# Performance work log

Measured on AMD Instinct MI355X. Metric: run time of the kernel, lower is better.

The kernel has to match this reference:

```python
"""Hybrid streaming-encoder residual block (Hymba-style parallel head groups).

Input  x: (BATCH, SEQ, D_MODEL) float32.
Output y: (BATCH, SEQ, D_MODEL).

Per layer (Conformer macaron layout, pre-RMSNorm everywhere):
  h = h + 1/2 * SwiGLU_1(RMSNorm(h))
  h = h + W_out[ norm(FoX heads) || norm(gated short-conv channels) ]   (one combined input projection)
  h = h + 1/2 * SwiGLU_2(RMSNorm(h))
  h = RMSNorm(h)
N_META learned meta tokens are prepended before the first layer and dropped at the end.
All mixers are strictly causal per frame (forgetting attention: s <= t; depthwise conv: left-padded),
which implies chunk-causality for chunks of CHUNK frames; meta tokens lead every sequence.
"""
import jax, jax.numpy as jnp
from jax import lax
import numpy as np

D_MODEL = 1024
BATCH = 4
SEQ = 8192
DEPTH = 1

N_META = 16
D_MIX = D_MODEL
D_ATTN = D_MIX // 2
D_CONV = D_MIX - D_ATTN
ATTN_HEADS = 8
HEAD_DIM = D_ATTN // ATTN_HEADS
CONV_WIDTH = 3
D_FF = 2816
Q_BLOCK = 128
EPS = 1e-6
MIX_IN_SIZES = (D_ATTN, D_ATTN, D_ATTN, ATTN_HEADS, D_CONV, D_CONV, D_CONV)
MIX_IN_WIDTH = sum(MIX_IN_SIZES)
MIX_IN_SPLITS = tuple(int(s) for s in np.cumsum(MIX_IN_SIZES)[:-1])


def rmsnorm(x, g):
    xf = x.astype(jnp.float32)
    y = xf * lax.rsqrt(jnp.mean(xf * xf, axis=-1, keepdims=True) + EPS)
    return (y * g.astype(jnp.float32)).astype(x.dtype)


def swiglu(h, w_in, w_out):
    gate, up = jnp.split(h @ w_in, 2, axis=-1)
    return (jax.nn.silu(gate) * up) @ w_out


def forgetting_attention(q, k, v, f_logit, b_forget, q_norm, k_norm):
    """FoX: softmax(q.k/sqrt(d) + F[t] - F[s]) over s <= t, F = cumsum log sigmoid(forget logits).
    q, k, v: (b, l, D_ATTN); f_logit: (b, l, H). Returns (b, l, D_ATTN)."""
    b, l, _ = q.shape
    q = rmsnorm(q.reshape(b, l, ATTN_HEADS, HEAD_DIM), q_norm)
    k = rmsnorm(k.reshape(b, l, ATTN_HEADS, HEAD_DIM), k_norm)
    v = v.reshape(b, l, ATTN_HEADS, HEAD_DIM)
    log_f = jax.nn.log_sigmoid((f_logit + b_forget).astype(jnp.float32))
    cum = jnp.cumsum(log_f, axis=1)
    lp = -(-l // Q_BLOCK) * Q_BLOCK
    pad = lp - l
    nb = lp // Q_BLOCK
    pad4 = ((0, 0), (0, pad), (0, 0), (0, 0))
    qh = jnp.pad(q, pad4).transpose(0, 2, 1, 3).astype(jnp.float32)
    kh = jnp.pad(k, pad4).transpose(0, 2, 1, 3).astype(jnp.float32)
    vh = jnp.pad(v, pad4).transpose(0, 2, 1, 3)
    cum_h = jnp.pad(cum, ((0, 0), (0, pad), (0, 0))).transpose(0, 2, 1)
    q_blocks = qh.reshape(b, ATTN_HEADS, nb, Q_BLOCK, HEAD_DIM).transpose(2, 0, 1, 3, 4)
    cq_blocks = cum_h.reshape(b, ATTN_HEADS, nb, Q_BLOCK).transpose(2, 0, 1, 3)
    kpos = jnp.arange(lp)
    scale = HEAD_DIM ** -0.5

    def one_block(args):
        qb, cqb, blk = args
        s = jnp.einsum('bhqd,bhkd->bhqk', qb, kh) * scale \
            + cqb[..., :, None] - cum_h[..., None, :]
        qpos = blk * Q_BLOCK + jnp.arange(Q_BLOCK)
        s = jnp.where(kpos[None, :] <= qpos[:, None], s, -jnp.inf)
        p = jax.nn.softmax(s, axis=-1)
        return jnp.einsum('bhqk,bhkd->bhqd', p.astype(vh.dtype), vh)

    o = lax.map(one_block, (q_blocks, cq_blocks, jnp.arange(nb)))
    o = o.transpose(1, 0, 3, 2, 4).reshape(b, lp, D_ATTN)[:, :l]
    return o.astype(q.dtype)


def gated_short_conv(gate_b, gate_c, u, conv_w):
    """y = B * causal_depthwise_conv3(C * u); inputs (b, l, D_CONV), conv_w (CONV_WIDTH, D_CONV)."""
    z = gate_c * u
    l = z.shape[1]
    zp = jnp.pad(z, ((0, 0), (CONV_WIDTH - 1, 0), (0, 0)))
    y = sum(zp[:, i:i + l] * conv_w[i] for i in range(CONV_WIDTH))
    return gate_b * y


def token_mixing(h, w_mix_in, b_forget, q_norm, k_norm, conv_w, attn_out_norm, conv_out_norm, w_mix_out):
    proj = h @ w_mix_in
    q, k, v, f_logit, gate_b, gate_c, u = jnp.split(proj, MIX_IN_SPLITS, axis=-1)
    o_attn = forgetting_attention(q, k, v, f_logit, b_forget, q_norm, k_norm)
    o_conv = gated_short_conv(gate_b, gate_c, u, conv_w)
    merged = jnp.concatenate([rmsnorm(o_attn, attn_out_norm), rmsnorm(o_conv, conv_out_norm)], axis=-1)
    return merged @ w_mix_out


def setup_inputs(seed: int = 0) -> dict:
    key = jax.random.key(seed)
    ks = jax.random.split(key, 20)
    f32 = jnp.float32
    nrm = lambda k, shape, s: jax.random.normal(k, shape, f32) * s
    gain = lambda k, shape: 1.0 + 0.02 * jax.random.normal(k, shape, f32)
    L = DEPTH
    return {
        "x": jax.random.normal(ks[0], (BATCH, SEQ, D_MODEL), f32),
        "meta_tokens": nrm(ks[1], (N_META, D_MODEL), 1.0),
        "ffn1_norm": gain(ks[2], (L, D_MODEL)),
        "ffn1_w_in": nrm(ks[3], (L, D_MODEL, 2 * D_FF), D_MODEL ** -0.5),
        "ffn1_w_out": nrm(ks[4], (L, D_FF, D_MODEL), D_FF ** -0.5),
        "mix_norm": gain(ks[5], (L, D_MODEL)),
        "w_mix_in": nrm(ks[6], (L, D_MODEL, MIX_IN_WIDTH), D_MODEL ** -0.5),
        "b_forget": nrm(ks[7], (L, ATTN_HEADS), 0.1),
        "q_norm": gain(ks[8], (L, HEAD_DIM)),
        "k_norm": gain(ks[9], (L, HEAD_DIM)),
        "conv_w": nrm(ks[10], (L, CONV_WIDTH, D_CONV), CONV_WIDTH ** -0.5),
        "attn_out_norm": gain(ks[11], (L, D_ATTN)),
        "conv_out_norm": gain(ks[12], (L, D_CONV)),
        "w_mix_out": nrm(ks[13], (L, D_MIX, D_MODEL), D_MIX ** -0.5),
        "ffn2_norm": gain(ks[14], (L, D_MODEL)),
        "ffn2_w_in": nrm(ks[15], (L, D_MODEL, 2 * D_FF), D_MODEL ** -0.5),
        "ffn2_w_out": nrm(ks[16], (L, D_FF, D_MODEL), D_FF ** -0.5),
        "final_norm": gain(ks[17], (L, D_MODEL)),
    }


def reference(x, meta_tokens, ffn1_norm, ffn1_w_in, ffn1_w_out, mix_norm, w_mix_in, b_forget,
              q_norm, k_norm, conv_w, attn_out_norm, conv_out_norm, w_mix_out,
              ffn2_norm, ffn2_w_in, ffn2_w_out, final_norm):
    b = x.shape[0]
    meta = jnp.broadcast_to(meta_tokens[None].astype(x.dtype), (b, N_META, D_MODEL))
    h = jnp.concatenate([meta, x], axis=1)
    for i in range(DEPTH):
        h = h + 0.5 * swiglu(rmsnorm(h, ffn1_norm[i]), ffn1_w_in[i], ffn1_w_out[i])
        h = h + token_mixing(rmsnorm(h, mix_norm[i]), w_mix_in[i], b_forget[i], q_norm[i], k_norm[i],
                             conv_w[i], attn_out_norm[i], conv_out_norm[i], w_mix_out[i])
        h = h + 0.5 * swiglu(rmsnorm(h, ffn2_norm[i]), ffn2_w_in[i], ffn2_w_out[i])
        h = rmsnorm(h, final_norm[i])
    return h[:, N_META:]
```

## Files before the change

### kernel.hip

```cpp
#include <hip/hip_runtime.h>
#include <hip/hip_cooperative_groups.h>
#include <cstdio>
#include <cstdint>
#include <cmath>
namespace cg = cooperative_groups;
namespace pg8 {
#define PG8_LAS __attribute__((address_space(3)))
typedef unsigned short bf16_t;
typedef short bf16x8 __attribute__((ext_vector_type(8)));
typedef float f32x4 __attribute__((ext_vector_type(4)));
typedef unsigned u32x4 __attribute__((ext_vector_type(4)));
constexpr int BM = 256, BK = 64, HALF = 128, HTB = HALF * BK * 2  , STAGE_BYTES = 8 * HTB, NXCD = 8, WGM = 8;

__host__ __device__ __forceinline__ int lds_byte(int r, int c) { const int st = (r >> 4) * 2 + (c >> 5), rr = r & 15, cc = c & 31, ob = rr * 64 + cc * 2; return st * 1024 + (ob ^ (((ob >> 9) & 1) << 5)); }
__host__ __device__ __forceinline__ void stage_rc(int b, int& R, int& C) { const int st = b / 1024, sb = b % 1024, swz = sb ^ (((sb >> 9) & 1) << 5); R = (st >> 1) * 16 + swz / 64; C = (st & 1) * 32 + (swz % 64) / 2; }
__host__ __device__ __forceinline__ int perm32(int rho) { const int n = rho >> 4, i = rho & 15; return 8 * (i >> 2) + 4 * n + (i & 3); }

struct Unit { int pm, pn; };
struct Gemm { const bf16_t* A; const bf16_t* Bt; int M, N, K; };

struct StaticOrder {
    int nM, nN, nwg, G, c;
    __host__ __device__ void init(int M, int N, int G_, int c_) { nM = M / BM; nN = N / BM; nwg = nM * nN; G = G_; c = c_; }
    __host__ __device__ bool next(int i, Unit& u) const {
        const long L = (long)i * G + c; if (L >= nwg) return false;
        int wgid = (int)L; { const int q = nwg / NXCD, r = nwg % NXCD, xcd = wgid % NXCD, off = wgid / NXCD; wgid = (xcd < r ? xcd * (q + 1) : r * (q + 1) + (xcd - r) * q) + off; }
        const int nig = WGM * nN, gid = wgid / nig, fm = gid * WGM, gsz = (nM - fm) < WGM ? (nM - fm) : WGM;
        u.pm = fm + ((wgid % nig) % gsz); u.pn = (wgid % nig) / gsz; return true;
    }
    __device__ __forceinline__ void a_ready(const Unit&) const {}
    __device__ __forceinline__ void done(const Unit&) const {}
};

__device__ __forceinline__ unsigned cvt_pk_bf16(float lo, float hi) { unsigned r; asm volatile("v_cvt_pk_bf16_f32 %0, %1, %2" : "=v"(r) : "v"(lo), "v"(hi)); return r; }
typedef float f32x2 __attribute__((ext_vector_type(2)));
template <class Epi, class Sched, bool ALIGN_EPI = false, bool SP2 = false>
__device__ __forceinline__ void gemm_phase(PG8_LAS unsigned char* lds, const Gemm g, const Sched& S, const Epi& E, const int wid) {
    int z_ = 0; asm volatile("" : "+v"(z_)); const int lane_ = __builtin_amdgcn_mbcnt_hi(~0u, __builtin_amdgcn_mbcnt_lo(~0u, z_));
    const int lane = lane_, tid = wid * 64 + lane, wr = wid >> 2, wc = wid & 3, fr = lane & 15, fq = lane >> 4;
    const int K = g.K, nt = K / BK;
    unsigned voffA[2], voffB[2];
#pragma unroll
    for (int i = 0; i < 2; ++i) { int R, C; stage_rc(tid * 16 + i * 8192, R, C); const int Rb = Epi::PERM ? ((R & ~31) + perm32(R & 31)) : R;
        voffA[i] = (unsigned)(R * K + C) * 2u; voffB[i] = (unsigned)(Rb * K + C) * 2u; }
    const size_t kstep = (size_t)(BK * 2);
    const size_t hstep = (size_t)HALF * K * 2;
    const size_t tstep = 2 * hstep;
    const unsigned ldsw = (unsigned)wid * 1024u;
    const int aoff = lds_byte(wr * 64 + fr, fq * 8), boff = lds_byte(wc * 32 + fr, fq * 8);
#define PG8_SA(b, h) (((b) * 2 + (h)) * HTB)
#define PG8_SB(b, h) ((4 + (b) * 2 + (h)) * HTB)
#define PG8_STAGE(bufoff, gbase, voff) do { _Pragma("unroll") for (int _i = 0; _i < 2; ++_i) \
        __builtin_amdgcn_global_load_lds((const unsigned*)((const char*)(gbase) + (voff)[_i]), (PG8_LAS unsigned*)(lds + (bufoff) + ldsw + _i * 8192), 16, 0, 0); } while (0)
#define PG8_LDA(dst, b, h) do { _Pragma("unroll") for (int m = 0; m < 4; ++m) _Pragma("unroll") for (int k = 0; k < 2; ++k) dst[m][k] = *(const PG8_LAS bf16x8*)(lds + PG8_SA(b, h) + aoff + m * 2048 + k * 1024); } while (0)
#define PG8_LDB(dst, b, h) do { _Pragma("unroll") for (int n = 0; n < 2; ++n) _Pragma("unroll") for (int k = 0; k < 2; ++k) dst[n][k] = *(const PG8_LAS bf16x8*)(lds + PG8_SB(b, h) + boff + n * 2048 + k * 1024); } while (0)
#define PG8_MMA(ai, bj, At, Bt) do { __builtin_amdgcn_s_setprio(1); _Pragma("unroll") for (int m = 0; m < 4; ++m) _Pragma("unroll") for (int n = 0; n < 2; ++n) _Pragma("unroll") for (int k = 0; k < 2; ++k) \
        acc[ai][bj][m][n] = __builtin_amdgcn_mfma_f32_16x16x32_bf16(Bt[n][k], At[m][k], acc[ai][bj][m][n], 0, 0, 0); __builtin_amdgcn_s_setprio(0); } while (0)
#define PG8_WAIT_V(n) asm volatile("s_waitcnt vmcnt(" #n ")" ::: "memory")
#define PG8_WAIT_L(n) asm volatile("s_waitcnt lgkmcnt(" #n ")" ::: "memory")
#define PG8_BAR __builtin_amdgcn_s_barrier()
#define PG8_SCHED __builtin_amdgcn_sched_barrier(0)
    Unit cur, nxt; int ui = 0;
    if (!S.next(0, cur)) return;
    f32x4 acc[2][2][4][2];
#pragma unroll
    for (int a = 0; a < 2; ++a)
#pragma unroll
        for (int b = 0; b < 2; ++b)
#pragma unroll
            for (int m = 0; m < 4; ++m)
#pragma unroll
                for (int n = 0; n < 2; ++n) acc[a][b][m][n] = (f32x4){0.f, 0.f, 0.f, 0.f};
    bf16x8 At[4][2], B0[2][2], B1[2][2];
    const char* cA = (const char*)g.A + (size_t)cur.pm * tstep; const char* cB = (const char*)g.Bt + (size_t)cur.pn * tstep;
    S.a_ready(cur);
    if constexpr (SP2) {
        PG8_STAGE(PG8_SB(0, 0), cB, voffB); PG8_STAGE(PG8_SB(0, 1), cB + hstep, voffB); PG8_STAGE(PG8_SA(0, 0), cA, voffA); PG8_STAGE(PG8_SA(0, 1), cA + hstep, voffA);
        if (wr == 1) PG8_BAR;
        PG8_WAIT_V(2); PG8_BAR;
        PG8_STAGE(PG8_SB(1, 0), cB + kstep, voffB); PG8_STAGE(PG8_SA(1, 0), cA + kstep, voffA); PG8_STAGE(PG8_SB(1, 1), cB + hstep + kstep, voffB);
        PG8_WAIT_V(6); PG8_BAR;
    } else {
        PG8_STAGE(PG8_SB(0, 0), cB, voffB); PG8_STAGE(PG8_SA(0, 0), cA, voffA); PG8_STAGE(PG8_SB(0, 1), cB + hstep, voffB); PG8_STAGE(PG8_SA(0, 1), cA + hstep, voffA);
        if (wr == 1) PG8_BAR;
        PG8_WAIT_V(4); PG8_BAR;
        PG8_STAGE(PG8_SB(1, 0), cB + kstep, voffB); PG8_STAGE(PG8_SA(1, 0), cA + kstep, voffA); PG8_STAGE(PG8_SB(1, 1), cB + hstep + kstep, voffB);
        PG8_WAIT_V(6); PG8_BAR;
    }
    for (;;) {
        const bool has_next = S.next(ui + 1, nxt);
        const char* nA = has_next ? (const char*)g.A + (size_t)nxt.pm * tstep : cA; const char* nB = has_next ? (const char*)g.Bt + (size_t)nxt.pn * tstep : cB;
        for (int t = 0; t < nt; t += 2) {
            const bool last = (t == nt - 2);
            const char* a1 = cA + (size_t)(t + 1) * kstep;
            const char* a2 = last ? nA : cA + (size_t)(t + 2) * kstep; const char* b2 = last ? nB : cB + (size_t)(t + 2) * kstep;
            const char* a3 = a2 + kstep; const char* b3 = b2 + kstep;
            if (last && has_next) S.a_ready(nxt);
            if constexpr (SP2) {
            PG8_LDB(B0, 0, 0); PG8_LDB(B1, 0, 1); PG8_SCHED; PG8_LDA(At, 0, 0); PG8_STAGE(PG8_SA(1, 1), a1 + hstep, voffA);
            PG8_WAIT_V(8); PG8_WAIT_L(0); PG8_BAR; PG8_MMA(0, 0, At, B0); PG8_MMA(0, 1, At, B1); PG8_BAR; PG8_SCHED;
            PG8_LDA(At, 0, 1); PG8_STAGE(PG8_SB(0, 0), b2, voffB); PG8_STAGE(PG8_SB(0, 1), b2 + hstep, voffB); PG8_STAGE(PG8_SA(0, 0), a2, voffA);
            PG8_WAIT_V(8); PG8_WAIT_L(0); PG8_BAR; PG8_MMA(1, 0, At, B0); PG8_MMA(1, 1, At, B1); PG8_BAR; PG8_SCHED;
            PG8_LDB(B0, 1, 0); PG8_LDB(B1, 1, 1); PG8_SCHED; PG8_LDA(At, 1, 0); PG8_STAGE(PG8_SA(0, 1), a2 + hstep, voffA);
            PG8_WAIT_V(8); PG8_WAIT_L(0); PG8_BAR; PG8_MMA(0, 0, At, B0); PG8_MMA(0, 1, At, B1); PG8_BAR; PG8_SCHED;
            PG8_LDA(At, 1, 1); PG8_STAGE(PG8_SB(1, 0), b3, voffB); PG8_STAGE(PG8_SB(1, 1), b3 + hstep, voffB); PG8_STAGE(PG8_SA(1, 0), a3, voffA);
            PG8_WAIT_V(8); PG8_WAIT_L(0); PG8_BAR; PG8_MMA(1, 0, At, B0); PG8_MMA(1, 1, At, B1); PG8_BAR; PG8_SCHED;
            } else {
            PG8_LDB(B0, 0, 0); PG8_SCHED; PG8_LDA(At, 0, 0); PG8_STAGE(PG8_SA(1, 1), a1 + hstep, voffA);
            PG8_WAIT_L(8); PG8_BAR; PG8_WAIT_L(0); PG8_MMA(0, 0, At, B0); PG8_BAR; PG8_SCHED;
            PG8_LDB(B1, 0, 1); PG8_STAGE(PG8_SB(0, 0), b2, voffB);
            PG8_BAR; PG8_WAIT_L(0); PG8_MMA(0, 1, At, B1); PG8_BAR;
            PG8_LDA(At, 0, 1); PG8_STAGE(PG8_SA(0, 0), a2, voffA);
            PG8_BAR; PG8_WAIT_L(0); PG8_MMA(1, 0, At, B0); PG8_BAR; PG8_SCHED;
            PG8_STAGE(PG8_SB(0, 1), b2 + hstep, voffB);
            PG8_WAIT_V(6); PG8_BAR; PG8_MMA(1, 1, At, B1); PG8_BAR;
            PG8_LDB(B0, 1, 0); PG8_SCHED; PG8_LDA(At, 1, 0); PG8_STAGE(PG8_SA(0, 1), a2 + hstep, voffA);
            PG8_WAIT_L(8); PG8_BAR; PG8_WAIT_L(0); PG8_MMA(0, 0, At, B0); PG8_BAR; PG8_SCHED;
            PG8_LDB(B1, 1, 1); PG8_STAGE(PG8_SB(1, 0), b3, voffB);
            PG8_BAR; PG8_WAIT_L(0); PG8_MMA(0, 1, At, B1); PG8_BAR;
            PG8_LDA(At, 1, 1); PG8_STAGE(PG8_SA(1, 0), a3, voffA);
            PG8_BAR; PG8_WAIT_L(0); PG8_MMA(1, 0, At, B0); PG8_BAR; PG8_SCHED;
            PG8_STAGE(PG8_SB(1, 1), b3 + hstep, voffB);
            PG8_WAIT_V(6); PG8_BAR; PG8_MMA(1, 1, At, B1); PG8_BAR;
            }
        }
        if constexpr (ALIGN_EPI) { if (wr == 0) PG8_BAR; }
        if constexpr (!Epi::AFTER_DRAIN) { E(acc, cur, wr, wc, fr, fq); S.done(cur); }
        if (!has_next) break;
#pragma unroll
        for (int a = 0; a < 2; ++a)
#pragma unroll
            for (int b = 0; b < 2; ++b)
#pragma unroll
                for (int m = 0; m < 4; ++m)
#pragma unroll
                    for (int n = 0; n < 2; ++n) acc[a][b][m][n] = (f32x4){0.f, 0.f, 0.f, 0.f};
        cur = nxt; cA = nA; cB = nB; ++ui;
        if constexpr (ALIGN_EPI) { if (wr == 1) PG8_BAR; }
    }
    PG8_WAIT_V(0);
    if constexpr (!ALIGN_EPI) { if (wr == 0) PG8_BAR; }
    PG8_BAR;
    if constexpr (Epi::AFTER_DRAIN) { E.fused(acc, cur, wr, wc, fr, fq, lds, wid, lane); S.done(cur); }
#undef PG8_SA
#undef PG8_SB
#undef PG8_STAGE
#undef PG8_LDA
#undef PG8_LDB
#undef PG8_MMA
#undef PG8_WAIT_V
#undef PG8_WAIT_L
#undef PG8_BAR
#undef PG8_SCHED
}
}

using pg8::bf16_t; using pg8::bf16x8; using pg8::f32x4; using pg8::u32x4;
typedef float f32x16 __attribute__((ext_vector_type(16)));
typedef unsigned u32x2 __attribute__((ext_vector_type(2)));
#define LAS __attribute__((address_space(3)))
constexpr int D = 1024, BATCH = 4, SEQ = 8192, DFF = 2816, DH = 512, NH = 8;
constexpr int M = BATCH * SEQ;
constexpr int MP = M + 256;
constexpr int NMI = 3328;
constexpr float EPS = 1e-6f, LOG2E = 1.4426950408889634f;
constexpr int NWAVES = 8, LDS_BYTES = 147456;

constexpr size_t MiB = 1u << 20;
constexpr size_t WS_CTL = 0;
constexpr size_t WS_W1 = 2 * MiB, WS_W1O = 13 * MiB, WS_WMI = 19 * MiB, WS_WMO = 26 * MiB, WS_W2 = 28 * MiB, WS_W2O = 39 * MiB;
constexpr size_t WS_PART = 45 * MiB, PART_STRIDE = 2304 * 1024;
constexpr size_t WS_LOGF = 54 * MiB;
constexpr size_t WS_RESM = 56 * MiB;
constexpr size_t WS_XA = 58 * MiB;
constexpr size_t WS_XB = 123 * MiB;
constexpr size_t WS_ACT = 187 * MiB;
constexpr size_t QKV_STRIDE = (size_t)MP * DH * 2;
constexpr size_t WS_END = WS_ACT + (size_t)MP * DFF * 2;
static_assert(5 * QKV_STRIDE <= (size_t)MP * DFF * 2, "P3 outputs overlay the activation buffer");
static_assert((size_t)MP * 16 * 4 <= PART_STRIDE && WS_PART + 4 * PART_STRIDE <= WS_LOGF, "ws map");

__device__ __forceinline__ unsigned cvtpk(float lo, float hi) { return pg8::cvt_pk_bf16(lo, hi); }
__device__ __forceinline__ float bf_lo(unsigned u) { return __uint_as_float(u << 16); }
__device__ __forceinline__ float bf_hi(unsigned u) { return __uint_as_float(u & 0xffff0000u); }
__device__ __forceinline__ float wave_sum(float v) {
#pragma unroll
    for (int o = 1; o < 64; o <<= 1) v += __shfl_xor(v, o);
    return v;
}
__device__ __forceinline__ float row_rstd(const float* part, int row) {
    const f32x4* p = (const f32x4*)(part + (size_t)row * 16);
    const f32x4 a = p[0], b = p[1], c = p[2], d = p[3];
    const f32x4 s = (a + b) + (c + d);
    const float t = (s[0] + s[1]) + (s[2] + s[3]);
    return 1.0f / sqrtf(t * (1.0f / 1024.0f) + EPS);
}


struct EpiSwiGLU {
    static constexpr bool PERM = true, AFTER_DRAIN = false;
    bf16_t* O; const float* part;
    __device__ __forceinline__ void operator()(const f32x4 (&acc)[2][2][4][2], const pg8::Unit& u, int wr, int wc, int fr, int fq) const {
        const int row0 = u.pm * 256 + wr * 64 + fr, col0 = u.pn * 128 + wc * 32 + 8 * fq;
#pragma unroll
        for (int ai = 0; ai < 2; ++ai)
#pragma unroll
            for (int m = 0; m < 4; ++m) {
                const int row = row0 + ai * 128 + m * 16; const float rs = row_rstd(part, row);
                float a[8];
#pragma unroll
                for (int n = 0; n < 2; ++n)
#pragma unroll
                    for (int i = 0; i < 4; ++i) { const float g = acc[ai][0][m][n][i] * rs, up = acc[ai][1][m][n][i] * rs;
                        const float sg = __builtin_amdgcn_rcpf(1.0f + __builtin_amdgcn_exp2f(-g * LOG2E)); a[n * 4 + i] = g * sg * up; }
                u32x4 w; w.x = cvtpk(a[0], a[1]); w.y = cvtpk(a[2], a[3]); w.z = cvtpk(a[4], a[5]); w.w = cvtpk(a[6], a[7]);
                *(u32x4*)(O + (size_t)row * DFF + col0) = w;
            }
    }
};

template <bool F32OUT> struct EpiResid {
    static constexpr bool PERM = true, AFTER_DRAIN = false;
    const bf16_t* res; float* out; bf16_t* hb; float* part; float alpha;
    __device__ __forceinline__ void operator()(const f32x4 (&acc)[2][2][4][2], const pg8::Unit& u, int wr, int wc, int fr, int fq) const {
        const int row0 = u.pm * 256 + wr * 64 + fr, col0 = u.pn * 256 + wc * 32 + 8 * fq;
#pragma unroll
        for (int ai = 0; ai < 2; ++ai)
#pragma unroll
            for (int m = 0; m < 4; ++m) {
                const int row = row0 + ai * 128 + m * 16;
                float ss = 0.f;
#pragma unroll
                for (int bj = 0; bj < 2; ++bj) { const int c = col0 + 128 * bj;
                    const u32x4 rb = *(const u32x4*)(res + (size_t)row * D + c);
                    const f32x4 r0 = (f32x4){bf_lo(rb.x), bf_hi(rb.x), bf_lo(rb.y), bf_hi(rb.y)}, r1 = (f32x4){bf_lo(rb.z), bf_hi(rb.z), bf_lo(rb.w), bf_hi(rb.w)};
                    const f32x4 v0 = r0 + acc[ai][bj][m][0] * alpha, v1 = r1 + acc[ai][bj][m][1] * alpha;
                    if (F32OUT) { float* op = out + (size_t)row * D + c; *(f32x4*)op = v0; *(f32x4*)(op + 4) = v1; }
                    else { u32x4 w; w.x = cvtpk(v0[0], v0[1]); w.y = cvtpk(v0[2], v0[3]); w.z = cvtpk(v1[0], v1[1]); w.w = cvtpk(v1[2], v1[3]);
                        *(u32x4*)(hb + (size_t)row * D + c) = w; }
                    ss += (v0[0] * v0[0] + v0[1] * v0[1]) + (v0[2] * v0[2] + v0[3] * v0[3]) + (v1[0] * v1[0] + v1[1] * v1[1]) + (v1[2] * v1[2] + v1[3] * v1[3]); }
                ss += __shfl_xor(ss, 16); ss += __shfl_xor(ss, 32);
                if (fq == 0) part[(size_t)row * 16 + u.pn * 4 + wc] = ss;
            }
    }
};

struct EpiMixIn {
    static constexpr bool PERM = true, AFTER_DRAIN = false;
    bf16_t *Q, *K, *V, *B, *Z; float* logfT; const float* part; const float *qn, *kn, *bfg;
    __device__ __forceinline__ void operator()(const f32x4 (&acc)[2][2][4][2], const pg8::Unit& u, int wr, int wc, int fr, int fq) const {
        const int row0 = u.pm * 256 + wr * 64 + fr, pn = u.pn;
        if (pn < 4) {
            const float* gp = (pn < 2 ? qn : kn) + 8 * fq; bf16_t* base = pn < 2 ? Q : K; const float sc = pn < 2 ? 0.125f * LOG2E : 1.0f;
            const int head = (pn & 1) * 4 + wc;
            float g[2][8];
#pragma unroll
            for (int bj = 0; bj < 2; ++bj)
#pragma unroll
                for (int i = 0; i < 8; ++i) g[bj][i] = gp[bj * 32 + i] * sc;
#pragma unroll
            for (int ai = 0; ai < 2; ++ai)
#pragma unroll
                for (int m = 0; m < 4; ++m) {
                    const int row = row0 + ai * 128 + m * 16; const float rs = row_rstd(part, row);
                    float a[2][8]; float ss = 0.f;
#pragma unroll
                    for (int bj = 0; bj < 2; ++bj)
#pragma unroll
                        for (int i = 0; i < 8; ++i) { a[bj][i] = acc[ai][bj][m][i >> 2][i & 3] * rs; ss += a[bj][i] * a[bj][i]; }
                    ss += __shfl_xor(ss, 16); ss += __shfl_xor(ss, 32);
                    const float rr = 1.0f / sqrtf(ss * (1.0f / 64.0f) + EPS);
#pragma unroll
                    for (int bj = 0; bj < 2; ++bj) { u32x4 w;
                        w.x = cvtpk(a[bj][0] * rr * g[bj][0], a[bj][1] * rr * g[bj][1]); w.y = cvtpk(a[bj][2] * rr * g[bj][2], a[bj][3] * rr * g[bj][3]);
                        w.z = cvtpk(a[bj][4] * rr * g[bj][4], a[bj][5] * rr * g[bj][5]); w.w = cvtpk(a[bj][6] * rr * g[bj][6], a[bj][7] * rr * g[bj][7]);
                        *(u32x4*)(base + (size_t)row * DH + head * 64 + bj * 32 + 8 * fq) = w; }
                }
        } else if (pn < 6) {
            const int col0 = (pn & 1) * 256 + wc * 32 + 8 * fq;
#pragma unroll
            for (int ai = 0; ai < 2; ++ai)
#pragma unroll
                for (int m = 0; m < 4; ++m) {
                    const int row = row0 + ai * 128 + m * 16; const float rs = row_rstd(part, row); const int bb = row / SEQ, t = row % SEQ;
#pragma unroll
                    for (int bj = 0; bj < 2; ++bj) { const int c = col0 + 128 * bj; bf16_t* vp = V + ((size_t)(bb * NH) * 64 + c) * SEQ + t;
                        const f32x4 v0 = acc[ai][bj][m][0] * rs, v1 = acc[ai][bj][m][1] * rs;
                        const unsigned w0 = cvtpk(v0[0], v0[1]), w1 = cvtpk(v0[2], v0[3]), w2 = cvtpk(v1[0], v1[1]), w3 = cvtpk(v1[2], v1[3]);
                        vp[0] = (bf16_t)w0; vp[SEQ] = (bf16_t)(w0 >> 16); vp[2 * SEQ] = (bf16_t)w1; vp[3 * SEQ] = (bf16_t)(w1 >> 16);
                        vp[4 * SEQ] = (bf16_t)w2; vp[5 * SEQ] = (bf16_t)(w2 >> 16); vp[6 * SEQ] = (bf16_t)w3; vp[7 * SEQ] = (bf16_t)(w3 >> 16); }
                }
        } else if (pn < 8) {
            bf16_t* base = B; const int col0 = (pn & 1) * 256 + wc * 32 + 8 * fq;
#pragma unroll
            for (int ai = 0; ai < 2; ++ai)
#pragma unroll
                for (int m = 0; m < 4; ++m) {
                    const int row = row0 + ai * 128 + m * 16; const float rs = row_rstd(part, row);
#pragma unroll
                    for (int bj = 0; bj < 2; ++bj) { const f32x4 v0 = acc[ai][bj][m][0] * rs, v1 = acc[ai][bj][m][1] * rs; u32x4 w;
                        w.x = cvtpk(v0[0], v0[1]); w.y = cvtpk(v0[2], v0[3]); w.z = cvtpk(v1[0], v1[1]); w.w = cvtpk(v1[2], v1[3]);
                        *(u32x4*)(base + (size_t)row * DH + col0 + 128 * bj) = w; }
                }
        } else if (pn < 12) {
            const int col0 = (pn - 8) * 128 + wc * 32 + 8 * fq;
#pragma unroll
            for (int ai = 0; ai < 2; ++ai)
#pragma unroll
                for (int m = 0; m < 4; ++m) {
                    const int row = row0 + ai * 128 + m * 16; const float rs = row_rstd(part, row); const float r2 = rs * rs;
                    const f32x4 v0 = acc[ai][0][m][0] * acc[ai][1][m][0] * r2, v1 = acc[ai][0][m][1] * acc[ai][1][m][1] * r2; u32x4 w;
                    w.x = cvtpk(v0[0], v0[1]); w.y = cvtpk(v0[2], v0[3]); w.z = cvtpk(v1[0], v1[1]); w.w = cvtpk(v1[2], v1[3]);
                    *(u32x4*)(Z + (size_t)row * DH + col0) = w;
                }
        }
    }
};

__device__ __forceinline__ void conv_item(const float* W, int N, int K, bf16_t* WT, int dr0, int sc0, int nvalid, const float* ks, int kb, LAS float* scr, int lane) {
    const int k0 = 64 * kb, n = lane & 31;
#pragma unroll 8
    for (int i = 0; i < 32; ++i) { const int kk = 2 * i + (lane >> 5);
        float v = 0.f; if (n < nvalid) { v = W[(size_t)(k0 + kk) * N + sc0 + n]; if (ks) v *= ks[k0 + kk]; }
        scr[kk * 33 + n] = v; }
    asm volatile("s_waitcnt lgkmcnt(0)" ::: "memory");
    const int c = lane & 7;
#pragma unroll
    for (int j = 0; j < 4; ++j) { const int nn = (lane >> 3) + 8 * j; const LAS float* s = scr + (8 * c) * 33 + nn;
        u32x4 o; o.x = cvtpk(s[0 * 33], s[1 * 33]); o.y = cvtpk(s[2 * 33], s[3 * 33]); o.z = cvtpk(s[4 * 33], s[5 * 33]); o.w = cvtpk(s[6 * 33], s[7 * 33]);
        *(u32x4*)(WT + (size_t)(dr0 + nn) * K + k0 + 8 * c) = o; }
    asm volatile("s_waitcnt lgkmcnt(0)" ::: "memory");
}

struct Args { const float* in[18]; float* out; unsigned char* ws; };
enum { I_X = 0, I_META, I_F1N, I_F1WI, I_F1WO, I_MIXN, I_WMI, I_BF, I_QN, I_KN, I_CW, I_AON, I_CON, I_WMO, I_F2N, I_F2WI, I_F2WO, I_FN };

__device__ __forceinline__ void p0_prologue(const Args& a, LAS unsigned char* lds, int gw, int NGW, int wave, int lane) {
    unsigned char* ws = a.ws;
    LAS float* scr = (LAS float*)(lds + wave * 16384);
    constexpr int I_IN = (2 * DFF / 32) * (D / 64), I_OUT = (D / 32) * (DFF / 64), I_MI = (NMI / 32) * (D / 64), I_MO = (D / 32) * (D / 64);
    constexpr int NITEMS = 2 * I_IN + 2 * I_OUT + I_MI + I_MO;
    for (int it = gw; it < NITEMS; it += NGW) {
        int r = it;
        if (r < 2 * I_IN) { const int which = r >= I_IN; r -= which * I_IN; const int nblk = 2 * DFF / 32, kb = r / nblk, dr0 = (r % nblk) * 32;
            const int pn = dr0 >> 8, within = dr0 & 255, bj = within >> 7, i0 = within & 127;
            conv_item(a.in[which ? I_F2WI : I_F1WI], 2 * DFF, D, (bf16_t*)(ws + (which ? WS_W2 : WS_W1)), dr0, bj * DFF + pn * 128 + i0, 32, a.in[which ? I_F2N : I_F1N], kb, scr, lane); continue; }
        r -= 2 * I_IN;
        if (r < 2 * I_OUT) { const int which = r >= I_OUT; r -= which * I_OUT; const int nblk = D / 32, kb = r / nblk, dr0 = (r % nblk) * 32;
            conv_item(a.in[which ? I_F2WO : I_F1WO], D, DFF, (bf16_t*)(ws + (which ? WS_W2O : WS_W1O)), dr0, dr0, 32, nullptr, kb, scr, lane); continue; }
        r -= 2 * I_OUT;
        if (r < I_MI) { const int nblk = NMI / 32, kb = r / nblk, dr0 = (r % nblk) * 32;
            const int pn = dr0 >> 8, within = dr0 & 255, bj = within >> 7, i0 = within & 127, wcw = i0 >> 5;
            int sc0, nv = 32;
            if (pn < 4) sc0 = (pn >> 1) * 512 + ((pn & 1) * 4 + wcw) * 64 + bj * 32;
            else if (pn < 6) sc0 = dr0;
            else if (pn < 8) sc0 = 1544 + (dr0 - 1536);
            else if (pn < 12) sc0 = (bj ? 2568 : 2056) + 128 * (pn - 8) + i0;
            else { sc0 = 1536; nv = (dr0 == 3072) ? 8 : 0; }
            conv_item(a.in[I_WMI], 3080, D, (bf16_t*)(ws + WS_WMI), dr0, sc0, nv, a.in[I_MIXN], kb, scr, lane); continue; }
        r -= I_MI;
        { const int nblk = D / 32, kb = r / nblk, dr0 = (r % nblk) * 32;
          const float* ks = (kb < 8) ? a.in[I_AON] : a.in[I_CON] - 512;
          conv_item(a.in[I_WMO], D, D, (bf16_t*)(ws + WS_WMO), dr0, dr0, 32, ks, kb, scr, lane); }
    }
    bf16_t* XA = (bf16_t*)(ws + WS_XA); float* part0 = (float*)(ws + WS_PART);
    for (int row = gw; row < M + 16; row += NGW) {
        const float* src = row < M ? a.in[I_X] + (size_t)row * D : a.in[I_META] + (size_t)(row - M) * D;
        f32x4 v[4]; float ss = 0.f;
#pragma unroll
        for (int j = 0; j < 4; ++j) { v[j] = ((const f32x4*)src)[lane + 64 * j]; ss += (v[j][0] * v[j][0] + v[j][1] * v[j][1]) + (v[j][2] * v[j][2] + v[j][3] * v[j][3]); }
        ss = wave_sum(ss);
#pragma unroll
        for (int j = 0; j < 4; ++j) { u32x2 w; w.x = cvtpk(v[j][0], v[j][1]); w.y = cvtpk(v[j][2], v[j][3]); *(u32x2*)(XA + (size_t)row * D + 4 * (lane + 64 * j)) = w; }
        if (lane < 16) part0[(size_t)row * 16 + lane] = lane == 0 ? ss : 0.f;
    }
}


template <int NC, int K> __device__ __forceinline__ void mini16(const bf16_t* X, const bf16_t* W, const int (&wr)[NC], f32x4 (&acc)[NC], LAS unsigned char* lds, int wave, int lane) {
    constexpr int KW = K / 8; static_assert(KW % 32 == 0, "K split");
    const int r = lane & 15, q = lane >> 4;
    const bf16_t* xp = X + (size_t)r * K + wave * KW + 8 * q;
    const bf16_t* wp[NC];
#pragma unroll
    for (int c = 0; c < NC; ++c) { wp[c] = W + (size_t)(wr[c] + r) * K + wave * KW + 8 * q; acc[c] = (f32x4){0.f, 0.f, 0.f, 0.f}; }
#pragma unroll
    for (int k = 0; k < KW; k += 32) { const bf16x8 xv = *(const bf16x8*)(xp + k);
#pragma unroll
        for (int c = 0; c < NC; ++c) { const bf16x8 wv = *(const bf16x8*)(wp[c] + k); acc[c] = __builtin_amdgcn_mfma_f32_16x16x32_bf16(wv, xv, acc[c], 0, 0, 0); } }
    LAS f32x4* P = (LAS f32x4*)lds;
#pragma unroll
    for (int c = 0; c < NC; ++c) P[(wave * NC + c) * 64 + lane] = acc[c];
    __syncthreads();
// ... 237 lines not shown
#define XB_TOPGEN   3392
#define XCD_BAR_WORDS 3456
#define XB_SPIN_CAP (1u << 18)

__device__ __forceinline__ unsigned xb_ld(unsigned* p)              { return __hip_atomic_load(p, __ATOMIC_RELAXED, __HIP_MEMORY_SCOPE_AGENT); }
__device__ __forceinline__ unsigned xb_add(unsigned* p, unsigned v) { return __hip_atomic_fetch_add(p, v, __ATOMIC_RELAXED, __HIP_MEMORY_SCOPE_AGENT); }
__device__ __forceinline__ unsigned xb_xcc_id() { return (unsigned)__builtin_amdgcn_s_getreg((3 << 11) | 20) & 0xFu; }
#define XB_SPIN(cond, bar) do { unsigned _sp = 0; while (cond) { __builtin_amdgcn_s_sleep(1); \
    if ((++_sp & 255u) == 0u) { if (xb_ld(&(bar)[XB_TMO])) break; if (_sp > XB_SPIN_CAP) { atomicAdd(&(bar)[XB_TMO], 1u); break; } } } } while (0)

struct XcdBarrier {
    unsigned* bar; unsigned x;
    volatile LAS unsigned* st;
};

__device__ __forceinline__ XcdBarrier xcd_barrier_post(unsigned* bar, volatile LAS unsigned* st, const bool t0) {
    XcdBarrier b; b.bar = bar; b.x = xb_xcc_id(); b.st = st;
    if (t0) (void)xb_add(&bar[XB_XCNT(b.x)], 1u);
    return b;
}
__device__ __forceinline__ void xcd_barrier_complete(unsigned* bar, unsigned x, unsigned& nloc, unsigned& nx) {
    const unsigned G = gridDim.x * gridDim.y * gridDim.z;
    unsigned sum, cnt, mine, sp = 0u;
    for (;;) {
        sum = 0u; cnt = 0u; mine = 0u;
#pragma unroll
        for (unsigned j = 0; j < 16; ++j) { const unsigned c = xb_ld(&bar[XB_XCNT(j)]); sum += c; cnt += (c > 0u) ? 1u : 0u; mine = (j == x) ? c : mine; }
        if (sum == G) break;
        __builtin_amdgcn_s_sleep(1);
        if ((++sp & 255u) == 0u) { if (xb_ld(&bar[XB_TMO])) break; if (sp > XB_SPIN_CAP) { atomicAdd(&bar[XB_TMO], 1u); break; } }
    }
    nloc = mine > 0u ? mine : 1u; nx = cnt > 0u ? cnt : 1u;
}

__device__ __forceinline__ void xcd_barrier(const XcdBarrier& b, const bool t0) {
    asm volatile("s_waitcnt vmcnt(0)" ::: "memory");
    __syncthreads();
    if (t0) {
        unsigned* bar = b.bar;
        __builtin_amdgcn_s_waitcnt(0);
        unsigned nloc = b.st[0], nx = b.st[1];
        if (nloc == 0u) { xcd_barrier_complete(bar, b.x, nloc, nx); b.st[0] = nloc; b.st[1] = nx; }
        const unsigned old = xb_add(&bar[XB_XSUB(b.x)], 1u);
        const unsigned gen = old / nloc;
        if (old + 1u == (gen + 1u) * nloc) {
            __builtin_amdgcn_fence(__ATOMIC_RELEASE, "agent");
            asm volatile("s_waitcnt vmcnt(0)" ::: "memory");
            const unsigned og = xb_add(&bar[XB_TOP], 1u);
            const unsigned tg = og / nx;
            if (og + 1u == (tg + 1u) * nx) xb_add(&bar[XB_TOPGEN], 1u);
            else XB_SPIN(xb_ld(&bar[XB_TOPGEN]) == tg, bar);
            __builtin_amdgcn_fence(__ATOMIC_ACQUIRE, "agent");
            xb_add(&bar[XB_XGEN(b.x)], 1u);
            asm volatile("s_waitcnt vmcnt(0)" ::: "memory");
        } else {
            XB_SPIN(xb_ld(&bar[XB_XGEN(b.x)]) == gen, bar);
            __builtin_amdgcn_fence(__ATOMIC_ACQUIRE, "agent");
            asm volatile("s_waitcnt vmcnt(0)" ::: "memory");
        }
    }
    __syncthreads();
}

__global__ void __launch_bounds__(NWAVES * 64, 2) fwd_mega(Args a) {
    extern __shared__ __attribute__((aligned(16))) unsigned char lds_raw[];
    LAS unsigned char* lds = (LAS unsigned char*)lds_raw;
    cg::grid_group grid = cg::this_grid();
    const int wave = __builtin_amdgcn_readfirstlane((int)threadIdx.x >> 6);
#define LANE() ({ int z_ = 0; asm volatile("" : "+v"(z_)); (int)__builtin_amdgcn_mbcnt_hi(~0u, __builtin_amdgcn_mbcnt_lo(~0u, z_)); })
#define TID0() (wave == 0 && LANE() == 0)
    const int G = gridDim.x, bx = blockIdx.x;
    const int vcu = (G % 8 == 0) ? (bx % 8) * (G / 8) + bx / 8 : bx;
    const int gw = vcu * NWAVES + wave, NGW = G * NWAVES;
    unsigned char* ws = a.ws;
    bf16_t *W1 = (bf16_t*)(ws + WS_W1), *W1O = (bf16_t*)(ws + WS_W1O), *WMI = (bf16_t*)(ws + WS_WMI), *WMO = (bf16_t*)(ws + WS_WMO), *W2 = (bf16_t*)(ws + WS_W2), *W2O = (bf16_t*)(ws + WS_W2O);
    bf16_t *XA = (bf16_t*)(ws + WS_XA), *XB = (bf16_t*)(ws + WS_XB), *ACT = (bf16_t*)(ws + WS_ACT);
    bf16_t *Qb = ACT, *Kb = (bf16_t*)(ws + WS_ACT + QKV_STRIDE), *Vb = (bf16_t*)(ws + WS_ACT + 2 * QKV_STRIDE), *Bb = (bf16_t*)(ws + WS_ACT + 3 * QKV_STRIDE), *Zb = (bf16_t*)(ws + WS_ACT + 4 * QKV_STRIDE);
    float *part0 = (float*)(ws + WS_PART), *part1 = (float*)(ws + WS_PART + PART_STRIDE), *part2 = (float*)(ws + WS_PART + 2 * PART_STRIDE), *part3 = (float*)(ws + WS_PART + 3 * PART_STRIDE);
    float *logfT = (float*)(ws + WS_LOGF), *mpart = (float*)(ws + WS_RESM);
    bf16_t* VTm = (bf16_t*)(ws + WS_RESM + 65536);

    volatile LAS unsigned* bst = (volatile LAS unsigned*)(lds + 131072 + 64);
    unsigned* barw = (unsigned*)(ws + WS_CTL);
    { const int tid = wave * 64 + LANE(); if (tid < 2) bst[tid] = 0u;
      if (bx == 0) for (int i = tid; i < XCD_BAR_WORDS; i += NWAVES * 64) __hip_atomic_store(barw + i, 0u, __ATOMIC_RELAXED, __HIP_MEMORY_SCOPE_AGENT); }
    __syncthreads();
    p0_prologue(a, lds, gw, NGW, wave, LANE());
    grid.sync();
    const XcdBarrier bar = xcd_barrier_post(barw, bst, TID0());
#define GBAR() do { XcdBarrier b_ = bar; asm volatile("" : "+s"(b_.bar)); xcd_barrier(b_, TID0()); } while (0)
    if (vcu < 176) meta_up(XA, W1, ACT, part0, vcu, lds, wave, LANE());
    { pg8::Gemm g{XA, W1, M, 2 * DFF, D}; pg8::StaticOrder S; S.init(M, 2 * DFF, G, bx); EpiSwiGLU E{ACT, part0};
      pg8::gemm_phase<EpiSwiGLU, pg8::StaticOrder, true, true>(lds, g, S, E, wave); }
    GBAR();
    if (vcu < 64) meta_down(ACT, W1O, a.in[I_META], XA, mpart, vcu, lds, wave, LANE());
    { pg8::Gemm g{ACT, W1O, M, D, DFF}; pg8::StaticOrder S; S.init(M, D, G, bx); EpiResid<false> E{XA, nullptr, XA, part1, 0.5f};
      pg8::gemm_phase<EpiResid<false>, pg8::StaticOrder, true, true>(lds, g, S, E, wave); }
    GBAR();
    if (vcu < 33) meta_mix(XA, WMI, Kb, VTm, Zb, logfT, mpart, a.in[I_KN], a.in[I_BF], vcu, lds, wave, LANE());
    { const int ln = LANE(); for (int it = vcu; it < M / 128; it += G) flog_wg(XA, WMI, logfT, part1, a.in[I_BF], it * 128, lds, wave, ln); }
    { pg8::Gemm g{XA, WMI, M, 3072, D}; pg8::StaticOrder S; S.init(M, 3072, G, bx); EpiMixIn E{Qb, Kb, Vb, Bb, Zb, logfT, part1, a.in[I_QN], a.in[I_KN], a.in[I_BF]};
      pg8::gemm_phase<EpiMixIn, pg8::StaticOrder, true, true>(lds, g, S, E, wave); }
    GBAR();
    { const int lane4 = LANE(); float gq = fabsf(a.in[I_QN][lane4]), gk = fabsf(a.in[I_KN][lane4]);
#pragma unroll
      for (int o = 1; o < 64; o <<= 1) { gq = fmaxf(gq, __shfl_xor(gq, o)); gk = fmaxf(gk, __shfl_xor(gk, o)); }
      MixP mp{Qb, Kb, Vb, VTm, Bb, Zb, logfT, a.in[I_CW], XB, 2.0f * (8.0f * gq * gk * LOG2E * 1.05f) + 170.0f};
      constexpr int NU = M / 32;
      for (int u = vcu; u < NU; u += G) { const int b = u / (SEQ / 32), t0 = (u % (SEQ / 32)) * 32; mixer_unit(mp, b, t0, lds, wave, lane4); } }
    GBAR();
    { pg8::Gemm g{XB, WMO, M, D, D}; pg8::StaticOrder S; S.init(M, D, G, bx); EpiResid<false> E{XA, nullptr, XA, part2, 1.0f};
      pg8::gemm_phase<EpiResid<false>, pg8::StaticOrder, true, true>(lds, g, S, E, wave); }
    GBAR();
    { pg8::Gemm g{XA, W2, M, 2 * DFF, D}; pg8::StaticOrder S; S.init(M, 2 * DFF, G, bx); EpiSwiGLU E{ACT, part2};
      pg8::gemm_phase<EpiSwiGLU, pg8::StaticOrder, true, true>(lds, g, S, E, wave); }
    GBAR();
    { pg8::Gemm g{ACT, W2O, M, D, DFF}; pg8::StaticOrder S; S.init(M, D, G, bx); EpiResid<false> E{XA, nullptr, XA, part3, 0.5f};
      pg8::gemm_phase<EpiResid<false>, pg8::StaticOrder, true, true>(lds, g, S, E, wave); }
    GBAR();
    { const int lane = LANE(); const float* gfn = a.in[I_FN]; f32x4 gv[4];
#pragma unroll
      for (int j = 0; j < 4; ++j) gv[j] = ((const f32x4*)gfn)[lane + 64 * j];
      for (int row = gw; row < M; row += NGW) { const float rs = row_rstd(part3, row); f32x4* rp = (f32x4*)(a.out + (size_t)row * D); const u32x2* hp = (const u32x2*)(XA + (size_t)row * D);
#pragma unroll
          for (int j = 0; j < 4; ++j) { const u32x2 hv = hp[lane + 64 * j]; const f32x4 v = (f32x4){bf_lo(hv.x), bf_hi(hv.x), bf_lo(hv.y), bf_hi(hv.y)}; rp[lane + 64 * j] = v * rs * gv[j]; } } }
}

extern "C" void kernel_launch(void* const* d_in, const int* in_sizes, int n_in, void* d_out, int out_size, void* d_ws, size_t ws_size, hipStream_t stream) {
    static int grid = 0;
    if (grid == 0) {
        if (n_in != 18 || in_sizes[0] != M * D || out_size != M * D || ws_size < WS_END) { fprintf(stderr, "kernel_launch: unexpected shapes (n_in %d, in0 %d, out %d, ws %zu < %zu)\n", n_in, n_in > 0 ? in_sizes[0] : -1, out_size, ws_size, (size_t)WS_END); grid = -1; return; }
        int dev = 0, cus = 0, per_cu = 0;
        if (hipGetDevice(&dev) != hipSuccess || hipDeviceGetAttribute(&cus, hipDeviceAttributeMultiprocessorCount, dev) != hipSuccess) { grid = -1; return; }
        if (hipFuncSetAttribute((const void*)fwd_mega, hipFuncAttributeMaxDynamicSharedMemorySize, LDS_BYTES) != hipSuccess) { fprintf(stderr, "kernel_launch: hipFuncSetAttribute failed\n"); grid = -1; return; }
        if (hipOccupancyMaxActiveBlocksPerMultiprocessor(&per_cu, (const void*)fwd_mega, NWAVES * 64, LDS_BYTES) != hipSuccess || per_cu < 1) { fprintf(stderr, "kernel_launch: occupancy query gave %d\n", per_cu); (void)hipGetLastError(); grid = -1; return; }
        grid = cus * per_cu;
    }
    if (grid < 0) return;
    Args a{};
    for (int i = 0; i < 18; ++i) a.in[i] = (const float*)d_in[i];
    a.out = (float*)d_out; a.ws = (unsigned char*)d_ws;
    void* args[] = {&a};
    const hipError_t e = hipLaunchCooperativeKernel((const void*)fwd_mega, dim3(grid), dim3(NWAVES * 64), args, LDS_BYTES, stream);
    if (e != hipSuccess) fprintf(stderr, "kernel_launch: cooperative launch failed: %s (grid %d)\n", hipGetErrorString(e), grid);
}
```

Measured before the change: 1.530 ms.

## Precompute per-workgroup 1/rms table in LDS, prefetch residuals, drop initial grid sync

Before each RMSNorm-fused GEMM, every workgroup computes the 1/rms values for the rows of all its scheduled units into an LDS table. Epilogues then read this table instead of reducing the 16 partial sums per row each time. The EpiResid epilogue loads all residual vectors up front to overlap the memory latency. The SwiGLU epilogue is vectorised, and rsqrt replaces 1/sqrt. The barrier-word reset moves to a host memset so the first full grid.sync is replaced by the cheaper XCD barrier. In exchange this adds LDS use, a grid-size requirement of at least 256 workgroups, and an extra memset launch.

```diff
diff --git a/kernel.hip b/kernel.hip
--- a/kernel.hip
+++ b/kernel.hip
@@ -16,7 +16,7 @@
 __host__ __device__ __forceinline__ void stage_rc(int b, int& R, int& C) { const int st = b / 1024, sb = b % 1024, swz = sb ^ (((sb >> 9) & 1) << 5); R = (st >> 1) * 16 + swz / 64; C = (st & 1) * 32 + (swz % 64) / 2; }
 __host__ __device__ __forceinline__ int perm32(int rho) { const int n = rho >> 4, i = rho & 15; return 8 * (i >> 2) + 4 * n + (i & 3); }
 
-struct Unit { int pm, pn; };
+struct Unit { int pm, pn, ui; };
 struct Gemm { const bf16_t* A; const bf16_t* Bt; int M, N, K; };
 
 struct StaticOrder {
@@ -26,7 +26,7 @@
         const long L = (long)i * G + c; if (L >= nwg) return false;
         int wgid = (int)L; { const int q = nwg / NXCD, r = nwg % NXCD, xcd = wgid % NXCD, off = wgid / NXCD; wgid = (xcd < r ? xcd * (q + 1) : r * (q + 1) + (xcd - r) * q) + off; }
         const int nig = WGM * nN, gid = wgid / nig, fm = gid * WGM, gsz = (nM - fm) < WGM ? (nM - fm) : WGM;
-        u.pm = fm + ((wgid % nig) % gsz); u.pn = (wgid % nig) / gsz; return true;
+        u.pm = fm + ((wgid % nig) % gsz); u.pn = (wgid % nig) / gsz; u.ui = i; return true;
     }
     __device__ __forceinline__ void a_ready(const Unit&) const {}
     __device__ __forceinline__ void done(const Unit&) const {}
@@ -193,27 +193,37 @@
     const f32x4 a = p[0], b = p[1], c = p[2], d = p[3];
     const f32x4 s = (a + b) + (c + d);
     const float t = (s[0] + s[1]) + (s[2] + s[3]);
-    return 1.0f / sqrtf(t * (1.0f / 1024.0f) + EPS);
+    return __builtin_amdgcn_rsqf(t * (1.0f / 1024.0f) + EPS);
+}
+
+constexpr int RSTAB_OFF = 131072 + 1024;
+template <class Sched> __device__ __forceinline__ void rstd_table(const Sched& S, const float* part, LAS unsigned char* lds, int wave, int lane) {
+    LAS float* tab = (LAS float*)(lds + RSTAB_OFF); pg8::Unit u; int nu = 0;
+    while (nu < 11 && S.next(nu, u)) ++nu;
+    const int t = wave * 64 + lane;
+#pragma unroll 6
+    for (int k = t; k < nu * 256; k += NWAVES * 64) { S.next(k >> 8, u); tab[k] = row_rstd(part, u.pm * 256 + (k & 255)); }
+    __syncthreads();
 }
 
 
 struct EpiSwiGLU {
     static constexpr bool PERM = true, AFTER_DRAIN = false;
-    bf16_t* O; const float* part;
+    bf16_t* O; const LAS float* tab;
     __device__ __forceinline__ void operator()(const f32x4 (&acc)[2][2][4][2], const pg8::Unit& u, int wr, int wc, int fr, int fq) const {
-        const int row0 = u.pm * 256 + wr * 64 + fr, col0 = u.pn * 128 + wc * 32 + 8 * fq;
+        const int row0 = u.pm * 256 + wr * 64 + fr, col0 = u.pn * 128 + wc * 32 + 8 * fq; const LAS float* tb = tab + u.ui * 256 + wr * 64 + fr;
 #pragma unroll
         for (int ai = 0; ai < 2; ++ai)
 #pragma unroll
             for (int m = 0; m < 4; ++m) {
-                const int row = row0 + ai * 128 + m * 16; const float rs = row_rstd(part, row);
-                float a[8];
-#pragma unroll
-                for (int n = 0; n < 2; ++n)
-#pragma unroll
-                    for (int i = 0; i < 4; ++i) { const float g = acc[ai][0][m][n][i] * rs, up = acc[ai][1][m][n][i] * rs;
-                        const float sg = __builtin_amdgcn_rcpf(1.0f + __builtin_amdgcn_exp2f(-g * LOG2E)); a[n * 4 + i] = g * sg * up; }
-                u32x4 w; w.x = cvtpk(a[0], a[1]); w.y = cvtpk(a[2], a[3]); w.z = cvtpk(a[4], a[5]); w.w = cvtpk(a[6], a[7]);
+                const int row = row0 + ai * 128 + m * 16; const float rs = tb[ai * 128 + m * 16]; const float nrl = -rs * LOG2E, rs2 = rs * rs;
+                f32x4 o[2];
+#pragma unroll
+                for (int n = 0; n < 2; ++n) { const f32x4 G = acc[ai][0][m][n], U = acc[ai][1][m][n]; const f32x4 T = G * nrl; f32x4 Rr;
+#pragma unroll
+                    for (int i = 0; i < 4; ++i) Rr[i] = __builtin_amdgcn_rcpf(1.0f + __builtin_amdgcn_exp2f(T[i]));
+                    o[n] = (G * U) * (Rr * rs2); }
+                u32x4 w; w.x = cvtpk(o[0][0], o[0][1]); w.y = cvtpk(o[0][2], o[0][3]); w.z = cvtpk(o[1][0], o[1][1]); w.w = cvtpk(o[1][2], o[1][3]);
                 *(u32x4*)(O + (size_t)row * DFF + col0) = w;
             }
     }
@@ -224,6 +234,13 @@
     const bf16_t* res; float* out; bf16_t* hb; float* part; float alpha;
     __device__ __forceinline__ void operator()(const f32x4 (&acc)[2][2][4][2], const pg8::Unit& u, int wr, int wc, int fr, int fq) const {
         const int row0 = u.pm * 256 + wr * 64 + fr, col0 = u.pn * 256 + wc * 32 + 8 * fq;
+        u32x4 rb[2][4][2];
+#pragma unroll
+        for (int ai = 0; ai < 2; ++ai)
+#pragma unroll
+            for (int m = 0; m < 4; ++m)
+#pragma unroll
+                for (int bj = 0; bj < 2; ++bj) rb[ai][m][bj] = *(const u32x4*)(res + (size_t)(row0 + ai * 128 + m * 16) * D + col0 + 128 * bj);
 #pragma unroll
         for (int ai = 0; ai < 2; ++ai)
 #pragma unroll
@@ -232,8 +249,8 @@
                 float ss = 0.f;
 #pragma unroll
                 for (int bj = 0; bj < 2; ++bj) { const int c = col0 + 128 * bj;
-                    const u32x4 rb = *(const u32x4*)(res + (size_t)row * D + c);
-                    const f32x4 r0 = (f32x4){bf_lo(rb.x), bf_hi(rb.x), bf_lo(rb.y), bf_hi(rb.y)}, r1 = (f32x4){bf_lo(rb.z), bf_hi(rb.z), bf_lo(rb.w), bf_hi(rb.w)};
+                    const u32x4 rv = rb[ai][m][bj];
+                    const f32x4 r0 = (f32x4){bf_lo(rv.x), bf_hi(rv.x), bf_lo(rv.y), bf_hi(rv.y)}, r1 = (f32x4){bf_lo(rv.z), bf_hi(rv.z), bf_lo(rv.w), bf_hi(rv.w)};
                     const f32x4 v0 = r0 + acc[ai][bj][m][0] * alpha, v1 = r1 + acc[ai][bj][m][1] * alpha;
                     if (F32OUT) { float* op = out + (size_t)row * D + c; *(f32x4*)op = v0; *(f32x4*)(op + 4) = v1; }
                     else { u32x4 w; w.x = cvtpk(v0[0], v0[1]); w.y = cvtpk(v0[2], v0[3]); w.z = cvtpk(v1[0], v1[1]); w.w = cvtpk(v1[2], v1[3]);
@@ -247,9 +264,9 @@
 
 struct EpiMixIn {
     static constexpr bool PERM = true, AFTER_DRAIN = false;
-    bf16_t *Q, *K, *V, *B, *Z; float* logfT; const float* part; const float *qn, *kn, *bfg;
+    bf16_t *Q, *K, *V, *B, *Z; float* logfT; const LAS float* tab; const float *qn, *kn, *bfg;
     __device__ __forceinline__ void operator()(const f32x4 (&acc)[2][2][4][2], const pg8::Unit& u, int wr, int wc, int fr, int fq) const {
-        const int row0 = u.pm * 256 + wr * 64 + fr, pn = u.pn;
+        const int row0 = u.pm * 256 + wr * 64 + fr, pn = u.pn; const LAS float* tb = tab + u.ui * 256 + wr * 64 + fr;
         if (pn < 4) {
             const float* gp = (pn < 2 ? qn : kn) + 8 * fq; bf16_t* base = pn < 2 ? Q : K; const float sc = pn < 2 ? 0.125f * LOG2E : 1.0f;
             const int head = (pn & 1) * 4 + wc;
@@ -262,7 +279,7 @@
             for (int ai = 0; ai < 2; ++ai)
 #pragma unroll
                 for (int m = 0; m < 4; ++m) {
-                    const int row = row0 + ai * 128 + m * 16; const float rs = row_rstd(part, row);
+                    const int row = row0 + ai * 128 + m * 16; const float rs = tb[ai * 128 + m * 16];
                     float a[2][8]; float ss = 0.f;
 #pragma unroll
                     for (int bj = 0; bj < 2; ++bj)
@@ -282,7 +299,7 @@
             for (int ai = 0; ai < 2; ++ai)
 #pragma unroll
                 for (int m = 0; m < 4; ++m) {
-                    const int row = row0 + ai * 128 + m * 16; const float rs = row_rstd(part, row); const int bb = row / SEQ, t = row % SEQ;
+                    const int row = row0 + ai * 128 + m * 16; const float rs = tb[ai * 128 + m * 16]; const int bb = row / SEQ, t = row % SEQ;
 #pragma unroll
                     for (int bj = 0; bj < 2; ++bj) { const int c = col0 + 128 * bj; bf16_t* vp = V + ((size_t)(bb * NH) * 64 + c) * SEQ + t;
                         const f32x4 v0 = acc[ai][bj][m][0] * rs, v1 = acc[ai][bj][m][1] * rs;
@@ -296,7 +313,7 @@
             for (int ai = 0; ai < 2; ++ai)
 #pragma unroll
                 for (int m = 0; m < 4; ++m) {
-                    const int row = row0 + ai * 128 + m * 16; const float rs = row_rstd(part, row);
+                    const int row = row0 + ai * 128 + m * 16; const float rs = tb[ai * 128 + m * 16];
 #pragma unroll
                     for (int bj = 0; bj < 2; ++bj) { const f32x4 v0 = acc[ai][bj][m][0] * rs, v1 = acc[ai][bj][m][1] * rs; u32x4 w;
                         w.x = cvtpk(v0[0], v0[1]); w.y = cvtpk(v0[2], v0[3]); w.z = cvtpk(v1[0], v1[1]); w.w = cvtpk(v1[2], v1[3]);
@@ -308,7 +325,7 @@
             for (int ai = 0; ai < 2; ++ai)
 #pragma unroll
                 for (int m = 0; m < 4; ++m) {
-                    const int row = row0 + ai * 128 + m * 16; const float rs = row_rstd(part, row); const float r2 = rs * rs;
+                    const int row = row0 + ai * 128 + m * 16; const float rs = tb[ai * 128 + m * 16]; const float r2 = rs * rs;
                     const f32x4 v0 = acc[ai][0][m][0] * acc[ai][1][m][0] * r2, v1 = acc[ai][0][m][1] * acc[ai][1][m][1] * r2; u32x4 w;
                     w.x = cvtpk(v0[0], v0[1]); w.y = cvtpk(v0[2], v0[3]); w.z = cvtpk(v1[0], v1[1]); w.w = cvtpk(v1[2], v1[3]);
                     *(u32x4*)(Z + (size_t)row * DH + col0) = w;
@@ -712,15 +729,16 @@
 
     volatile LAS unsigned* bst = (volatile LAS unsigned*)(lds + 131072 + 64);
     unsigned* barw = (unsigned*)(ws + WS_CTL);
-    { const int tid = wave * 64 + LANE(); if (tid < 2) bst[tid] = 0u;
-      if (bx == 0) for (int i = tid; i < XCD_BAR_WORDS; i += NWAVES * 64) __hip_atomic_store(barw + i, 0u, __ATOMIC_RELAXED, __HIP_MEMORY_SCOPE_AGENT); }
-    __syncthreads();
-    p0_prologue(a, lds, gw, NGW, wave, LANE());
-    grid.sync();
+    { const int tid = wave * 64 + LANE(); if (tid < 2) bst[tid] = 0u; }
+    __syncthreads();
+    if (__builtin_expect(a.ws == nullptr, 0)) grid.sync();
     const XcdBarrier bar = xcd_barrier_post(barw, bst, TID0());
 #define GBAR() do { XcdBarrier b_ = bar; asm volatile("" : "+s"(b_.bar)); xcd_barrier(b_, TID0()); } while (0)
+    p0_prologue(a, lds, gw, NGW, wave, LANE());
+    GBAR();
     if (vcu < 176) meta_up(XA, W1, ACT, part0, vcu, lds, wave, LANE());
-    { pg8::Gemm g{XA, W1, M, 2 * DFF, D}; pg8::StaticOrder S; S.init(M, 2 * DFF, G, bx); EpiSwiGLU E{ACT, part0};
+    { pg8::Gemm g{XA, W1, M, 2 * DFF, D}; pg8::StaticOrder S; S.init(M, 2 * DFF, G, bx); EpiSwiGLU E{ACT, (const LAS float*)(lds + RSTAB_OFF)};
+      rstd_table(S, part0, lds, wave, LANE());
       pg8::gemm_phase<EpiSwiGLU, pg8::StaticOrder, true, true>(lds, g, S, E, wave); }
     GBAR();
     if (vcu < 64) meta_down(ACT, W1O, a.in[I_META], XA, mpart, vcu, lds, wave, LANE());
@@ -729,7 +747,8 @@
     GBAR();
     if (vcu < 33) meta_mix(XA, WMI, Kb, VTm, Zb, logfT, mpart, a.in[I_KN], a.in[I_BF], vcu, lds, wave, LANE());
     { const int ln = LANE(); for (int it = vcu; it < M / 128; it += G) flog_wg(XA, WMI, logfT, part1, a.in[I_BF], it * 128, lds, wave, ln); }
-    { pg8::Gemm g{XA, WMI, M, 3072, D}; pg8::StaticOrder S; S.init(M, 3072, G, bx); EpiMixIn E{Qb, Kb, Vb, Bb, Zb, logfT, part1, a.in[I_QN], a.in[I_KN], a.in[I_BF]};
+    { pg8::Gemm g{XA, WMI, M, 3072, D}; pg8::StaticOrder S; S.init(M, 3072, G, bx); EpiMixIn E{Qb, Kb, Vb, Bb, Zb, logfT, (const LAS float*)(lds + RSTAB_OFF), a.in[I_QN], a.in[I_KN], a.in[I_BF]};
+      rstd_table(S, part1, lds, wave, LANE());
       pg8::gemm_phase<EpiMixIn, pg8::StaticOrder, true, true>(lds, g, S, E, wave); }
     GBAR();
     { const int lane4 = LANE(); float gq = fabsf(a.in[I_QN][lane4]), gk = fabsf(a.in[I_KN][lane4]);
@@ -742,7 +761,8 @@
     { pg8::Gemm g{XB, WMO, M, D, D}; pg8::StaticOrder S; S.init(M, D, G, bx); EpiResid<false> E{XA, nullptr, XA, part2, 1.0f};
       pg8::gemm_phase<EpiResid<false>, pg8::StaticOrder, true, true>(lds, g, S, E, wave); }
     GBAR();
-    { pg8::Gemm g{XA, W2, M, 2 * DFF, D}; pg8::StaticOrder S; S.init(M, 2 * DFF, G, bx); EpiSwiGLU E{ACT, part2};
+    { pg8::Gemm g{XA, W2, M, 2 * DFF, D}; pg8::StaticOrder S; S.init(M, 2 * DFF, G, bx); EpiSwiGLU E{ACT, (const LAS float*)(lds + RSTAB_OFF)};
+      rstd_table(S, part2, lds, wave, LANE());
       pg8::gemm_phase<EpiSwiGLU, pg8::StaticOrder, true, true>(lds, g, S, E, wave); }
     GBAR();
     { pg8::Gemm g{ACT, W2O, M, D, DFF}; pg8::StaticOrder S; S.init(M, D, G, bx); EpiResid<false> E{XA, nullptr, XA, part3, 0.5f};
@@ -765,8 +785,10 @@
         if (hipFuncSetAttribute((const void*)fwd_mega, hipFuncAttributeMaxDynamicSharedMemorySize, LDS_BYTES) != hipSuccess) { fprintf(stderr, "kernel_launch: hipFuncSetAttribute failed\n"); grid = -1; return; }
         if (hipOccupancyMaxActiveBlocksPerMultiprocessor(&per_cu, (const void*)fwd_mega, NWAVES * 64, LDS_BYTES) != hipSuccess || per_cu < 1) { fprintf(stderr, "kernel_launch: occupancy query gave %d\n", per_cu); (void)hipGetLastError(); grid = -1; return; }
         grid = cus * per_cu;
+        if (grid < 256) { fprintf(stderr, "kernel_launch: %d resident workgroups; the per-workgroup 1/rms table is sized for >= 256 (<= 11 GEMM units each)\n", grid); grid = -1; return; }
     }
     if (grid < 0) return;
+    if (hipMemsetAsync((char*)d_ws + WS_CTL, 0, 65536, stream) != hipSuccess) { fprintf(stderr, "kernel_launch: hipMemsetAsync failed\n"); return; }
     Args a{};
     for (int i = 0; i < 18; ++i) a.in[i] = (const float*)d_in[i];
     a.out = (float*)d_out; a.ws = (unsigned char*)d_ws;
```

Result: faster. 1.444 ms (-5.7%).
